# Kernel tuning notes

Measured on AMD Instinct MI355X. Metric: run time of the kernel, lower is better.

Reference implementation:

```python
import math
import jax, jax.numpy as jnp
from jax import lax

D_MODEL = 1024
BATCH = 2
SEQ = 8192
DEPTH = 4

N_MIXERS = 3
HEAD_DIM = 64
PLE_DIM = 256
D_FF = 4 * D_MODEL
NORM_EPS = 1e-6
NEG_INF = -1e30
Q_BLOCK = 128

REL_BUCKETS = 32
REL_MAX_DIST = 128
REL_HEADS = D_MODEL // HEAD_DIM

DA_HEADS = D_MODEL // (2 * HEAD_DIM)
DA_IN = 3 * D_MODEL

NSA_HEADS = D_MODEL // HEAD_DIM
NSA_KV_GROUPS = 4
NSA_GROUP_SIZE = NSA_HEADS // NSA_KV_GROUPS
NSA_CMP_LEN = 32
NSA_CMP_STRIDE = 16
NSA_CMP_HIDDEN = 256
NSA_SEL_LEN = 64
NSA_TOP_N = 16
NSA_WINDOW = 512
NSA_Q_CHUNK = 64
NSA_FORCE_SCORE = 1e4
NSA_KV_DIM = NSA_KV_GROUPS * HEAD_DIM
NSA_IN = NSA_HEADS * HEAD_DIM + 6 * NSA_KV_DIM + 3 * NSA_HEADS

FOX_HEADS = D_MODEL // HEAD_DIM
FOX_IN = 3 * D_MODEL + FOX_HEADS

N_DA = (DEPTH + 2) // 3
N_NSA = (DEPTH + 1) // 3
N_FOX = DEPTH // 3


def rmsnorm(x, g):
    xf = x.astype(jnp.float32)
    y = xf * lax.rsqrt(jnp.mean(xf * xf, axis=-1, keepdims=True) + NORM_EPS)
    return (y * g.astype(jnp.float32)).astype(x.dtype)


def t5_bucket(dist):
    n = jnp.maximum(dist, 0)
    max_exact = REL_BUCKETS // 2
    nf = jnp.maximum(n, 1).astype(jnp.float32)
    large = max_exact + (jnp.log(nf / max_exact) / math.log(REL_MAX_DIST / max_exact)
                         * (REL_BUCKETS - max_exact)).astype(jnp.int32)
    large = jnp.minimum(large, REL_BUCKETS - 1)
    return jnp.where(n < max_exact, n, large)


def masked_softmax(s, mask):
    s = jnp.where(mask, s.astype(jnp.float32), NEG_INF)
    return jnp.where(mask, jax.nn.softmax(s, axis=-1), 0.0)


def query_blocks(a, blk):
    B, S = a.shape[:2]
    return jnp.moveaxis(a.reshape(B, S // blk, blk, *a.shape[2:]), 1, 0)


def merge_blocks(o):
    o = jnp.moveaxis(o, 0, 1)
    return o.reshape(o.shape[0], -1, *o.shape[3:])


def diff_attention(h, w_in, lam, subln_g, w_out, rel_bias, lam_init):
    B, S, _ = h.shape
    q, k, v = jnp.split(h @ w_in, 3, axis=-1)
    q = q.reshape(B, S, DA_HEADS, 2, HEAD_DIM)
    k = k.reshape(B, S, DA_HEADS, 2, HEAD_DIM)
    v = v.reshape(B, S, DA_HEADS, 2 * HEAD_DIM)
    lf = lam.astype(jnp.float32)
    lam_full = jnp.exp(jnp.sum(lf[0] * lf[1])) - jnp.exp(jnp.sum(lf[2] * lf[3])) + lam_init
    scale = HEAD_DIM ** -0.5
    key_pos = jnp.arange(S)

    def block(args):
        qb, q0 = args
        t = q0 + jnp.arange(Q_BLOCK)
        dist = t[:, None] - key_pos[None, :]
        mask = dist >= 0
        bias = rel_bias[t5_bucket(dist)].astype(jnp.float32)
        bias = jnp.moveaxis(bias, -1, 0).reshape(DA_HEADS, 2, Q_BLOCK, S)
        s = jnp.einsum('bqhcd,bkhcd->bhcqk', qb, k).astype(jnp.float32) * scale + bias[None]
        pr = masked_softmax(s, mask)
        a = pr[:, :, 0] - lam_full * pr[:, :, 1]
        return jnp.einsum('bhqk,bkhe->bqhe', a.astype(v.dtype), v)

    starts = jnp.arange(S // Q_BLOCK) * Q_BLOCK
    o = merge_blocks(lax.map(block, (query_blocks(q, Q_BLOCK), starts)))
    o = rmsnorm(o, subln_g) * (1.0 - lam_init)
    return o.reshape(B, S, D_MODEL) @ w_out


def nsa_attention(h, w_in, cmp_pe, cmp_w1, cmp_w2, w_out, rel_bias):
    B, S, _ = h.shape
    G, R, hd, Qc = NSA_KV_GROUPS, NSA_GROUP_SIZE, HEAD_DIM, NSA_Q_CHUNK
    proj = h @ w_in
    nq = NSA_HEADS * hd
    q = proj[..., :nq].reshape(B, S, G, R, hd)
    kv = proj[..., nq:nq + 6 * NSA_KV_DIM].reshape(B, S, 6, G, hd)
    k_cmp, v_cmp, k_sel, v_sel, k_win, v_win = [kv[:, :, i] for i in range(6)]
    gates = jax.nn.sigmoid(proj[..., nq + 6 * NSA_KV_DIM:].reshape(B, S, G, R, 3))
    scale = hd ** -0.5

    n_cmp = (S - NSA_CMP_LEN) // NSA_CMP_STRIDE + 1
    tok = jnp.arange(n_cmp)[:, None] * NSA_CMP_STRIDE + jnp.arange(NSA_CMP_LEN)[None, :]

    def compress(a, pe, w1, w2):
        blk = a[:, tok] + pe[None, None, :, None, :]
        blk = jnp.moveaxis(blk, 3, 2).reshape(B, n_cmp, G, NSA_CMP_LEN * hd)
        return jax.nn.gelu(blk @ w1) @ w2

    kc = compress(k_cmp, cmp_pe[0], cmp_w1[0], cmp_w2[0])
    vc = compress(v_cmp, cmp_pe[1], cmp_w1[1], cmp_w2[1])
    cmp_start = jnp.arange(n_cmp) * NSA_CMP_STRIDE
    cmp_end = cmp_start + NSA_CMP_LEN - 1

    n_sel_blk = S // NSA_SEL_LEN
    n_top = min(NSA_TOP_N, n_sel_blk)
    sel_start = jnp.arange(n_sel_blk) * NSA_SEL_LEN
    overlap = ((cmp_start[:, None] < sel_start[None, :] + NSA_SEL_LEN)
               & (cmp_end[:, None] >= sel_start[None, :])).astype(jnp.float32)
    ks_blk = jnp.moveaxis(k_sel.reshape(B, n_sel_blk, NSA_SEL_LEN, G, hd), 3, 1)
    vs_blk = jnp.moveaxis(v_sel.reshape(B, n_sel_blk, NSA_SEL_LEN, G, hd), 3, 1)

    pad = ((0, 0), (NSA_WINDOW, 0), (0, 0), (0, 0))
    kw_pad = jnp.pad(k_win, pad)
    vw_pad = jnp.pad(v_win, pad)

    rel = rel_bias.reshape(REL_BUCKETS, G, R)
    b_idx = jnp.arange(B)[:, None, None, None]
    g_idx = jnp.arange(G)[None, :, None, None]
    j_blk = jnp.arange(n_sel_blk)
    K_sel = n_top * NSA_SEL_LEN

    def chunk(args):
        qc, gc, q0 = args
        t = q0 + jnp.arange(Qc)
        d_c = t[:, None] - cmp_end[None, :]
        m_c = d_c >= 0
        b_c = jnp.moveaxis(rel[t5_bucket(d_c)], (2, 3), (0, 1)).astype(jnp.float32)
        s_c = jnp.einsum('bqgrd,bngd->bgrqn', qc, kc).astype(jnp.float32) * scale + b_c
        p_c = masked_softmax(s_c, m_c)
        o_c = jnp.einsum('bgrqn,bngd->bqgrd', p_c.astype(vc.dtype), vc)
        imp = jnp.einsum('bgrqn,nj->bgqj', p_c, overlap)
        cur = t // NSA_SEL_LEN
        forced = (j_blk[None, :] == 0) | (j_blk[None, :] == cur[:, None]) | (j_blk[None, :] == cur[:, None] - 1)
        valid = sel_start[None, :] <= t[:, None]
        imp = jnp.where(valid, jnp.where(forced, NSA_FORCE_SCORE, imp), -1.0)
        _, sel = lax.top_k(imp, n_top)
        k_g = ks_blk[b_idx, g_idx, sel].reshape(B, G, Qc, K_sel, hd)
        v_g = vs_blk[b_idx, g_idx, sel].reshape(B, G, Qc, K_sel, hd)
        pos = (sel[..., None] * NSA_SEL_LEN + jnp.arange(NSA_SEL_LEN)).reshape(B, G, Qc, K_sel)
        d_s = t[None, None, :, None] - pos
        m_s = (d_s >= 0)[:, :, None]
        b_s = jnp.moveaxis(rel[t5_bucket(d_s), g_idx], -1, 2).astype(jnp.float32)
        s_s = jnp.einsum('bqgrd,bgqkd->bgrqk', qc, k_g).astype(jnp.float32) * scale + b_s
        p_s = masked_softmax(s_s, m_s)
        o_s = jnp.einsum('bgrqk,bgqkd->bqgrd', p_s.astype(v_g.dtype), v_g)
        kw = lax.dynamic_slice_in_dim(kw_pad, q0, NSA_WINDOW + Qc, axis=1)
        vw = lax.dynamic_slice_in_dim(vw_pad, q0, NSA_WINDOW + Qc, axis=1)
        w_pos = q0 - NSA_WINDOW + jnp.arange(NSA_WINDOW + Qc)
        d_w = t[:, None] - w_pos[None, :]
        m_w = (d_w >= 0) & (d_w < NSA_WINDOW) & (w_pos[None, :] >= 0)
        b_w = jnp.moveaxis(rel[t5_bucket(d_w)], (2, 3), (0, 1)).astype(jnp.float32)
        s_w = jnp.einsum('bqgrd,bkgd->bgrqk', qc, kw).astype(jnp.float32) * scale + b_w
        p_w = masked_softmax(s_w, m_w)
        o_w = jnp.einsum('bgrqk,bkgd->bqgrd', p_w.astype(vw.dtype), vw)
        return gc[..., 0:1] * o_c + gc[..., 1:2] * o_s + gc[..., 2:3] * o_w

    starts = jnp.arange(S // Qc) * Qc
    o = merge_blocks(lax.map(chunk, (query_blocks(q, Qc), query_blocks(gates, Qc), starts)))
    return o.reshape(B, S, D_MODEL) @ w_out


def forgetting_attention(h, w_in, b_f, w_out):
    B, S, _ = h.shape
    proj = h @ w_in
    q = proj[..., :D_MODEL].reshape(B, S, FOX_HEADS, HEAD_DIM)
    k = proj[..., D_MODEL:2 * D_MODEL].reshape(B, S, FOX_HEADS, HEAD_DIM)
    v = proj[..., 2 * D_MODEL:3 * D_MODEL].reshape(B, S, FOX_HEADS, HEAD_DIM)
    log_f = jax.nn.log_sigmoid((proj[..., 3 * D_MODEL:] + b_f).astype(jnp.float32))
    c = jnp.cumsum(log_f, axis=1)
    c_k = jnp.moveaxis(c, 1, 2)
    scale = HEAD_DIM ** -0.5
    key_pos = jnp.arange(S)

    def block(args):
        qb, cq, q0 = args
        t = q0 + jnp.arange(Q_BLOCK)
        mask = t[:, None] >= key_pos[None, :]
        decay = jnp.moveaxis(cq, 1, 2)[..., None] - c_k[:, :, None, :]
        s = jnp.einsum('bqhd,bkhd->bhqk', qb, k).astype(jnp.float32) * scale + decay
        pr = masked_softmax(s, mask)
        return jnp.einsum('bhqk,bkhd->bqhd', pr.astype(v.dtype), v)

    starts = jnp.arange(S // Q_BLOCK) * Q_BLOCK
    o = merge_blocks(lax.map(block, (query_blocks(q, Q_BLOCK), query_blocks(c, Q_BLOCK), starts)))
    return o.reshape(B, S, D_MODEL) @ w_out


def sqrelu_mlp(h, w1, w2):
    return jnp.square(jax.nn.relu(h @ w1)) @ w2


def setup_inputs(seed: int = 0) -> dict:
    key = jax.random.key(seed)
    ks = list(jax.random.split(key, 24))

    def nrm(i, shape, scale):
        return jax.random.normal(ks[i], shape, jnp.float32) * scale

    D = D_MODEL
    return {
        'x': nrm(0, (BATCH, SEQ, D), 1.0),
        'p': nrm(1, (DEPTH, BATCH, SEQ, PLE_DIM), 1.0),
        'rel_bias': nrm(2, (REL_BUCKETS, REL_HEADS), 0.5),
        'norm_g': 1.0 + nrm(3, (DEPTH, 4, D), 0.02),
        'mlp_w1': nrm(4, (DEPTH, D, D_FF), D ** -0.5),
        'mlp_w2': nrm(5, (DEPTH, D_FF, D), D_FF ** -0.5),
        'ple_w': nrm(6, (DEPTH, PLE_DIM, D), PLE_DIM ** -0.5),
        'ple_gate_w': nrm(7, (DEPTH, D, D), D ** -0.5),
        'da_w_in': nrm(8, (N_DA, D, DA_IN), D ** -0.5),
        'da_lambda': nrm(9, (N_DA, 4, HEAD_DIM), 0.1),
        'da_subln': 1.0 + nrm(10, (N_DA, 2 * HEAD_DIM), 0.02),
        'da_w_out': nrm(11, (N_DA, D, D), D ** -0.5),
        'nsa_w_in': nrm(12, (N_NSA, D, NSA_IN), D ** -0.5),
        'nsa_cmp_pe': nrm(13, (N_NSA, 2, NSA_CMP_LEN, HEAD_DIM), 0.1),
        'nsa_cmp_w1': nrm(14, (N_NSA, 2, NSA_CMP_LEN * HEAD_DIM, NSA_CMP_HIDDEN), (NSA_CMP_LEN * HEAD_DIM) ** -0.5),
        'nsa_cmp_w2': nrm(15, (N_NSA, 2, NSA_CMP_HIDDEN, HEAD_DIM), NSA_CMP_HIDDEN ** -0.5),
        'nsa_w_out': nrm(16, (N_NSA, D, D), D ** -0.5),
        'fox_w_in': nrm(17, (N_FOX, D, FOX_IN), D ** -0.5),
        'fox_b_f': 3.0 + nrm(18, (N_FOX, FOX_HEADS), 1.0),
        'fox_w_out': nrm(19, (N_FOX, D, D), D ** -0.5),
    }


def reference(x, p, rel_bias, norm_g, mlp_w1, mlp_w2, ple_w, ple_gate_w,
              da_w_in, da_lambda, da_subln, da_w_out,
              nsa_w_in, nsa_cmp_pe, nsa_cmp_w1, nsa_cmp_w2, nsa_w_out,
              fox_w_in, fox_b_f, fox_w_out):
    ia, ib, ic = 0, 0, 0
    for i in range(DEPTH):
        g = norm_g[i]
        h = rmsnorm(x, g[0])
        kind = i % N_MIXERS
        if kind == 0:
# ... rest of the reference not shown
```

## Files before the change

### kernel.hip

```cpp
#include <hip/hip_runtime.h>
#include <hip/hip_cooperative_groups.h>
#include <cstdio>
#include <cstdint>
namespace cg = cooperative_groups;
#ifndef REP_PK
#define REP_PK -1
#endif
#ifndef REP_LAYER
#define REP_LAYER -1
#endif
#ifndef EXTRA_SYNC
#define EXTRA_SYNC 0
#endif
#ifndef ONE_LAUNCH
#define ONE_LAUNCH 1
#endif
__device__ __forceinline__ int otid() { int t = (int)threadIdx.x; asm volatile("" : "+v"(t)); return t; }
template <class T> __device__ __forceinline__ T* oq(T* p) { asm volatile("" : "+s"(p)); return p; }
__device__ __forceinline__ int oqi(int v) { asm volatile("" : "+s"(v)); return v; }
namespace pg8 {
#define PG8_LAS __attribute__((address_space(3)))
typedef unsigned short bf16_t;
typedef short bf16x8 __attribute__((ext_vector_type(8)));
typedef float f32x4 __attribute__((ext_vector_type(4)));
// ... 202 lines not shown
};
template <int ACT  > struct EpiAct {
    static constexpr bool PERM = true, AFTER_DRAIN = false;
    bf16_t* O; int ld;
    __device__ __forceinline__ void operator()(const f32x4 (&acc)[2][2][4][2], const Unit& u, int wr, int wc, int fr, int fq) const {
        PG8_FOR8({ if (ACT == 1) { _Pragma("unroll") for (int i = 0; i < 4; ++i) { const float a = fmaxf(v0[i], 0.f), b = fmaxf(v1[i], 0.f); v0[i] = a * a; v1[i] = b * b; } }
            *(u32x4*)(O + (unsigned)(((unsigned)u.pm * BM + lrow) * ld + u.pn * BM + lcol)) = pack8(v0, v1); })
    }
};
struct EpiGate {
    static constexpr bool PERM = true, AFTER_DRAIN = false;
    float* X; const bf16_t* PW;
    __device__ __forceinline__ void operator()(const f32x4 (&acc)[2][2][4][2], const Unit& u, int wr, int wc, int fr, int fq) const {
        PG8_FOR8({ const unsigned off = ((unsigned)u.pm * BM + lrow) * 1024 + u.pn * BM + lcol; float* xp = X + off;
            const u32x4 pw = *(const u32x4*)(PW + off); f32x4 x0 = *(const f32x4*)xp, x1 = *(const f32x4*)(xp + 4);
            x0[0] += sigmoidf_(v0[0]) * __uint_as_float(pw.x << 16); x0[1] += sigmoidf_(v0[1]) * __uint_as_float(pw.x & 0xffff0000u);
            x0[2] += sigmoidf_(v0[2]) * __uint_as_float(pw.y << 16); x0[3] += sigmoidf_(v0[3]) * __uint_as_float(pw.y & 0xffff0000u);
            x1[0] += sigmoidf_(v1[0]) * __uint_as_float(pw.z << 16); x1[1] += sigmoidf_(v1[1]) * __uint_as_float(pw.z & 0xffff0000u);
            x1[2] += sigmoidf_(v1[2]) * __uint_as_float(pw.w << 16); x1[3] += sigmoidf_(v1[3]) * __uint_as_float(pw.w & 0xffff0000u);
            *(f32x4*)xp = x0; *(f32x4*)(xp + 4) = x1; })
    }
};
struct EpiNsaA {
    static constexpr bool PERM = true, AFTER_DRAIN = false;
    bf16_t *QH, *QL, *KH, *KL; float qscale;
    __device__ __forceinline__ void operator()(const f32x4 (&acc)[2][2][4][2], const Unit& u, int wr, int wc, int fr, int fq) const {
        const int pn = u.pn;
        PG8_FOR8({ const unsigned row = (unsigned)u.pm * BM + lrow; u32x4 h, l;
            if (pn < 4) { split8(v0 * qscale, v1 * qscale, h, l); const unsigned off = row * 1024 + pn * 256 + lcol; *(u32x4*)(QH + off) = h; *(u32x4*)(QL + off) = l; }
            else { split8(v0, v1, h, l); const unsigned b = row >> 13, s = row & 8191; const int g = lcol >> 6, d = lcol & 63;
                const unsigned off = ((b * 4 + g) * 8192 + s) * 64 + d; *(u32x4*)(KH + off) = h; *(u32x4*)(KL + off) = l; } })
    }
};
struct EpiNsaB {
    static constexpr bool PERM = true, AFTER_DRAIN = false;
    bf16_t *VC, *KS, *KW; float* GATE;
    __device__ __forceinline__ void operator()(const f32x4 (&acc)[2][2][4][2], const Unit& u, int wr, int wc, int fr, int fq) const {
        const int pn = u.pn;
        PG8_FOR8({ const unsigned row = (unsigned)u.pm * BM + lrow;
            if (pn == 0) { const unsigned b = row >> 13, s = row & 8191; const int g = lcol >> 6, d = lcol & 63; *(u32x4*)(VC + ((b * 4 + g) * 8192 + s) * 64 + d) = pack8(v0, v1); }
            else if (pn == 1) { const unsigned b = row >> 13, s = row & 8191; const unsigned g = lcol >> 6, d = lcol & 63;
                *(u32x4*)(KS + (((((b * 4 + g) * 128 + (s >> 6)) * 2 + ((s >> 5) & 1)) * 4 + (d >> 4)) * 512 + ((((d >> 3) & 1) * 32 + (s & 31)) * 8))) = pack8(v0, v1); }
            else if (pn == 2) { *(u32x4*)(KW + row * 256 + lcol) = pack8(v0, v1); }
            else if (lcol < 48) { f32x4 o0, o1; _Pragma("unroll") for (int i = 0; i < 4; ++i) { o0[i] = sigmoidf_(v0[i]); o1[i] = sigmoidf_(v1[i]); }
                *(f32x4*)(GATE + row * 48 + lcol) = o0; *(f32x4*)(GATE + row * 48 + lcol + 4) = o1; } })
    }
};
}
namespace fa {
using pg8::bf16_t; using pg8::bf16x8; using pg8::f32x4; using pg8::u32x4; using pg8::u32x2;
typedef float f32x16 __attribute__((ext_vector_type(16)));
#define LAS __attribute__((address_space(3)))
constexpr int ROWB = 144;
constexpr int L_K0 = 0, L_K1 = 9216, L_V0 = 18432, L_V1 = 36864, L_B0 = 55296, L_B1 = 55552, L_TAB = 55808, L_END = 56320;
constexpr float NEGV = -1e30f;
__device__ __forceinline__ int crow(int r, int hi) { return (r & 3) + 8 * (r >> 2) + 4 * hi; }
__device__ __forceinline__ float ex2(float v) { return __builtin_amdgcn_exp2f(v); }
__device__ __forceinline__ bf16x8 packp(const f32x16& p, int s) {
    u32x4 w; w.x = pg8::cvt_pk_bf16(p[8 * s + 0], p[8 * s + 1]); w.y = pg8::cvt_pk_bf16(p[8 * s + 2], p[8 * s + 3]);
    w.z = pg8::cvt_pk_bf16(p[8 * s + 4], p[8 * s + 5]); w.w = pg8::cvt_pk_bf16(p[8 * s + 6], p[8 * s + 7]); return __builtin_bit_cast(bf16x8, w);
}
struct FlashArgs {
    const bf16_t* Q; int ldq;
    const bf16_t* K; int ldk;
    const bf16_t* Vt; int ldv;
    int q0, t_lo, t_hi, pa, pb, window;
    const float* kbias;
    const float* tab;
    bf16_t* O; int ldo;
    const float* gate; int ldg;
};
__device__ __forceinline__ float xhalf_max(float m) { auto rr = __builtin_amdgcn_permlane32_swap(__float_as_uint(m), __float_as_uint(m), false, false); return fmaxf(__uint_as_float(rr[0]), __uint_as_float(rr[1])); }
#define FA_GK(t) do { kreg = *(const u32x4*)(a.K + (size_t)(64 * (t) + srow) * a.ldk + sch * 8); } while (0)
#define FA_GV(t) do { _Pragma("unroll") for (int i_ = 0; i_ < NVB; ++i_) vreg[i_] = *(const u32x4*)(a.Vt + (size_t)(srow + 64 * i_) * a.ldv + 64 * (t) + sch * 8); \
    if (BIAS == 1) { if (tid < 16) breg = *(const f32x4*)(a.kbias + 64 * (t) + 4 * tid); } } while (0)
#define FA_SK(b_) do { *(LAS u32x4*)(lds + ((b_) ? L_K1 : L_K0) + srow * ROWB + sch * 16) = kreg; } while (0)
#define FA_SV(b_) do { _Pragma("unroll") for (int i_ = 0; i_ < NVB; ++i_) *(LAS u32x4*)(lds + ((b_) ? L_V1 : L_V0) + (srow + 64 * i_) * ROWB + sch * 16) = vreg[i_]; \
    if (BIAS == 1) { if (tid < 16) *(LAS f32x4*)(lds + ((b_) ? L_B1 : L_B0) + 16 * tid) = breg; } } while (0)
template <int DV, int BIAS, bool MAIN, int DIR>
__device__ __forceinline__ void fa_iter(LAS unsigned char* lds, const FlashArgs& a, const int t, const int tid, const int srow, const int sch, const int r32, const int hi, const int qw0, const int qpos,
                                        const bf16x8 (&qf)[4], f32x16 (&o)[DV / 32], f32x16& c0, f32x16& c1, float& m_run, float& l_run, bool& cur_needed, u32x4& kreg, u32x4 (&vreg)[DV / 64], f32x4& breg) {
    constexpr int NVB = DV / 64, NDB = DV / 32;
    const LAS float* tabL = (const LAS float*)(lds + L_TAB);
    const int t1 = t + DIR, t2 = t + 2 * DIR;
    const bool hk = MAIN || (t2 >= a.t_lo && t2 <= a.t_hi), hv = MAIN || (t1 >= a.t_lo && t1 <= a.t_hi);
    if (hk) FA_GK(t2);
    if (hv) FA_GV(t1);
    bool nn = MAIN;
    if (!MAIN) { if (hv) { const int minp = a.pa * (64 * t1) + a.pb, maxp = minp + a.pa * 63; nn = (minp <= qw0 + 31) && (maxp > qw0 - a.window); } }
    const bool cn = MAIN || cur_needed;
    bool skip_b2 = false;
    if (cn) {
        if (BIAS == 1) {
            const LAS unsigned char* bb = lds + ((t & 1) ? L_B1 : L_B0);
#pragma unroll
            for (int g = 0; g < 4; ++g) { const f32x4 b0 = *(const LAS f32x4*)(bb + (8 * g + 4 * hi) * 4), b1 = *(const LAS f32x4*)(bb + (32 + 8 * g + 4 * hi) * 4);
#pragma unroll
                for (int i = 0; i < 4; ++i) { c0[4 * g + i] += b0[i]; c1[4 * g + i] += b1[i]; } }
        }
        if (!MAIN) {
            const int minpos = a.pa * (64 * t) + a.pb, maxpos = minpos + a.pa * 63;
            const bool full = (maxpos <= qw0) && (minpos > qw0 + 31 - a.window);
            const bool nearb = (BIAS == 2) && (maxpos >= qw0 - 127);
            if (!full || nearb) {
#pragma unroll
                for (int r = 0; r < 16; ++r) { const int kv = crow(r, hi); const int d0_ = qpos - (minpos + a.pa * kv), d1_ = d0_ - 32 * a.pa;
                    if (BIAS == 2) { c0[r] += tabL[min(max(d0_, 0), 127)]; c1[r] += tabL[min(max(d1_, 0), 127)]; }
                    if (d0_ < 0 || d0_ >= a.window) c0[r] = NEGV;
                    if (d1_ < 0 || d1_ >= a.window) c1[r] = NEGV; }
            }
        }
        float mx = fmaxf(c0[0], c1[0]);
#pragma unroll
        for (int r = 1; r < 16; ++r) mx = fmaxf(mx, fmaxf(c0[r], c1[r]));
        mx = xhalf_max(mx);
        const bool real = m_run > -1e29f, seen = mx > -1e29f;
        if (DIR < 0) skip_b2 = !__any(!real || mx > -150.f);
        if (__any(real ? (mx > 8.f) : seen)) {
            const float dl = real ? fmaxf(mx, 0.f) : (seen ? mx : 0.f);
            const float al = real ? ex2(-dl) : 0.f;
            m_run = real ? (m_run + dl) : (seen ? mx : m_run);
            l_run *= al;
#pragma unroll
// ... 42 lines not shown
    if (hv) FA_SV((t + 1) & 1);
    __syncthreads();
    if (nn) { c0 = n0; c1 = n1; }
    cur_needed = nn;
}
template <int DV, int BIAS, int OUT, int DIR = 1>
__device__ __forceinline__ void flash_unit_reg(LAS unsigned char* lds, const FlashArgs& a) {
    const int tid = otid(), lane = tid & 63, wid = __builtin_amdgcn_readfirstlane(tid >> 6), r32 = lane & 31, hi = lane >> 5;
    const int srow = tid >> 3, sch = tid & 7;
    constexpr int NVB = DV / 64, NDB = DV / 32;
    u32x4 kreg, vreg[NVB]; f32x4 breg = (f32x4){0.f, 0.f, 0.f, 0.f};
    const int tfirst = (DIR > 0) ? a.t_lo : a.t_hi;
    FA_GK(tfirst);
    if (BIAS == 2) { if (tid < 128) *(LAS float*)(lds + L_TAB + 4 * tid) = a.tab[tid]; }
    bf16x8 qf[4];
#pragma unroll
    for (int d0 = 0; d0 < 4; ++d0) qf[d0] = *(const bf16x8*)(a.Q + (size_t)(32 * wid + r32) * a.ldq + 16 * d0 + 8 * hi);
    FA_SK(tfirst & 1);
    __syncthreads();
    const int qw0 = a.q0 + 32 * wid, qpos = qw0 + r32;
    float m_run = NEGV, l_run = 0.f;
    f32x16 o[NDB], c0, c1;
#pragma unroll
    for (int i = 0; i < NDB; ++i)
#pragma unroll
        for (int r = 0; r < 16; ++r) o[i][r] = 0.f;
#pragma unroll
    for (int r = 0; r < 16; ++r) { c0[r] = 0.f; c1[r] = 0.f; }
    bool cur_needed = false;
    int tm0, tm1;
    { const int lim = (BIAS == 2) ? (a.q0 - 128) : a.q0;
      const int num = lim - a.pb - 63 * a.pa;
      int tl = (num >= 0) ? (num / (64 * a.pa)) - 1 : -1;
      tl = min(tl, a.t_hi - 2);
      int tf = a.t_lo;
      if (a.window < (1 << 29)) { const int x = a.q0 + 255 - a.window - a.pb; if (x >= 0) tf = max(tf, x / (64 * a.pa) + 1); }
      tm0 = tf + 1; tm1 = tl + 1;
      if (tm1 < tm0) { tm0 = a.t_hi + 1; tm1 = tm0; } }
    if (DIR > 0) {
        int t = a.t_lo - 1;
        for (; t < tm0 && t <= a.t_hi; ++t) fa_iter<DV, BIAS, false, 1>(lds, a, t, tid, srow, sch, r32, hi, qw0, qpos, qf, o, c0, c1, m_run, l_run, cur_needed, kreg, vreg, breg);
        for (; t < tm1; ++t) fa_iter<DV, BIAS, true, 1>(lds, a, t, tid, srow, sch, r32, hi, qw0, qpos, qf, o, c0, c1, m_run, l_run, cur_needed, kreg, vreg, breg);
        for (; t <= a.t_hi; ++t) fa_iter<DV, BIAS, false, 1>(lds, a, t, tid, srow, sch, r32, hi, qw0, qpos, qf, o, c0, c1, m_run, l_run, cur_needed, kreg, vreg, breg);
    } else {
        const int tfull = (a.q0 - a.pb - 63 * a.pa >= 0) ? (a.q0 - a.pb - 63 * a.pa) / (64 * a.pa) : -1;
        int t = a.t_hi + 1;
        for (; t > tfull && t >= a.t_lo; --t) fa_iter<DV, BIAS, false, -1>(lds, a, t, tid, srow, sch, r32, hi, qw0, qpos, qf, o, c0, c1, m_run, l_run, cur_needed, kreg, vreg, breg);
        for (; t >= a.t_lo + 2; --t) fa_iter<DV, BIAS, true, -1>(lds, a, t, tid, srow, sch, r32, hi, qw0, qpos, qf, o, c0, c1, m_run, l_run, cur_needed, kreg, vreg, breg);
        for (; t >= a.t_lo; --t) fa_iter<DV, BIAS, false, -1>(lds, a, t, tid, srow, sch, r32, hi, qw0, qpos, qf, o, c0, c1, m_run, l_run, cur_needed, kreg, vreg, breg);
    }
    const float l_tot = l_run + __shfl_xor(l_run, 32);
    float inv = (m_run > -1e29f) ? 1.0f / l_tot : 0.f;
    if (OUT == 1) inv *= a.gate[(size_t)(32 * wid + r32) * a.ldg];
    bf16_t* orow = a.O + (size_t)(32 * wid + r32) * a.ldo;
#pragma unroll
    for (int db = 0; db < NDB; ++db)
#pragma unroll
        for (int g = 0; g < 4; ++g) { u32x2 w; w.x = pg8::cvt_pk_bf16(o[db][4 * g] * inv, o[db][4 * g + 1] * inv); w.y = pg8::cvt_pk_bf16(o[db][4 * g + 2] * inv, o[db][4 * g + 3] * inv);
            *(u32x2*)(orow + 32 * db + 8 * g + 4 * hi) = w; }
}
#undef FA_GK
#undef FA_GV
#undef FA_SK
#undef FA_SV
__device__ __forceinline__ void glds16(const void* gsrc, unsigned lds_dst) { unsigned keep;
    asm volatile("s_mov_b32 %0, m0\n\ts_mov_b32 m0, %2\n\ts_nop 0\n\tglobal_load_lds_dwordx4 %1, off\n\ts_mov_b32 m0, %0" : "=&s"(keep) : "v"(gsrc), "s"(lds_dst) : "memory"); }
__device__ __forceinline__ void glds4(const void* gsrc, unsigned lds_dst) { unsigned keep;
    asm volatile("s_mov_b32 %0, m0\n\ts_mov_b32 m0, %2\n\ts_nop 0\n\tglobal_load_lds_dword %1, off\n\ts_mov_b32 m0, %0" : "=&s"(keep) : "v"(gsrc), "s"(lds_dst) : "memory"); }
constexpr int D_K = 0, D_V = 32768, D_B = 32768 + 4 * 16384, D_TAB = D_B + 4 * 256, D_END = D_TAB + 512;
template <int DV, int BIAS, int OUT>
__device__ __forceinline__ void flash_unit(LAS unsigned char* lds, const FlashArgs& a) {
    const int tid = otid(), lane = tid & 63, wid = __builtin_amdgcn_readfirstlane(tid >> 6), r32 = lane & 31, hi = lane >> 5;
    constexpr int NVB = DV / 64, NDB = DV / 32, VSLOT = DV * 128, NP = 1 + NVB + (BIAS == 1 ? 1 : 0);
    static_assert(NP == 2 || NP == 3, "counted waits are written for 2 or 3 DMA pieces per wave and tile");
    const int drow = lane >> 3, dchunk = (lane & 7) ^ (((8 * wid + drow) >> 1) & 7);
    const bf16_t* ksrc = a.K + (size_t)(8 * wid + drow) * a.ldk + dchunk * 8;
    const bf16_t* vsrc = a.Vt + (size_t)(8 * wid + drow) * a.ldv + dchunk * 8;
    const unsigned lds0 = (unsigned)(__UINTPTR_TYPE__)lds;
#define FA_ISSUE(t_, s_) do { const unsigned so_ = (unsigned)__builtin_amdgcn_readfirstlane(s_); \
        glds16(ksrc + (size_t)(64 * (t_)) * a.ldk, (unsigned)__builtin_amdgcn_readfirstlane((int)(lds0 + D_K + so_ * 8192 + wid * 1024))); \
        _Pragma("unroll") for (int i_ = 0; i_ < NVB; ++i_) glds16(vsrc + (size_t)(64 * i_) * a.ldv + 64 * (t_), (unsigned)__builtin_amdgcn_readfirstlane((int)(lds0 + D_V + so_ * VSLOT + (wid + 8 * i_) * 1024))); \
        if (BIAS == 1) glds4(a.kbias + 64 * (t_) + lane, (unsigned)__builtin_amdgcn_readfirstlane((int)(lds0 + D_B + so_ * 256))); } while (0)
    int s_cur = 0;
    FA_ISSUE(a.t_lo, 0);
    if (a.t_lo + 1 <= a.t_hi) FA_ISSUE(a.t_lo + 1, 1);
    if (a.t_lo + 2 <= a.t_hi) FA_ISSUE(a.t_lo + 2, 2);
    if (BIAS == 2) { if (tid < 128) *(LAS float*)(lds + D_TAB + 4 * tid) = a.tab[tid]; }
    bf16x8 qf[4];
#pragma unroll
    for (int d0 = 0; d0 < 4; ++d0) qf[d0] = *(const bf16x8*)(a.Q + (size_t)(32 * wid + r32) * a.ldq + 16 * d0 + 8 * hi);
    asm volatile("" : "+v"(qf[0]), "+v"(qf[1]), "+v"(qf[2]), "+v"(qf[3]));
    asm volatile("s_waitcnt vmcnt(0) lgkmcnt(0)" ::: "memory");
    __builtin_amdgcn_s_barrier();
    asm volatile("" ::: "memory");
    const int qw0 = a.q0 + 32 * wid, qpos = qw0 + r32;
    float m_run = NEGV, l_run = 0.f;
    f32x16 o[NDB];
#pragma unroll
    for (int i = 0; i < NDB; ++i)
#pragma unroll
        for (int r = 0; r < 16; ++r) o[i][r] = 0.f;
    const LAS float* tabL = (const LAS float*)(lds + D_TAB);
    const int sw0 = ((r32 >> 1) & 7), sw1 = (((32 + r32) >> 1) & 7);
    for (int t = a.t_lo; t <= a.t_hi; ++t) {
        if (t + 2 <= a.t_hi) { if (NP == 3) asm volatile("s_waitcnt vmcnt(3)" ::: "memory"); else asm volatile("s_waitcnt vmcnt(2)" ::: "memory"); }
        else asm volatile("s_waitcnt vmcnt(0)" ::: "memory");
        asm volatile("s_waitcnt lgkmcnt(0)" ::: "memory");
        __builtin_amdgcn_s_barrier();
        asm volatile("" ::: "memory");
        const int s_nn = (s_cur + 3) & 3;
        if (t + 3 <= a.t_hi) FA_ISSUE(t + 3, s_nn);
        const int minpos = a.pa * (64 * t) + a.pb, maxpos = minpos + a.pa * 63;
// ... 583 lines not shown
            tr_job(args.in[IN_W1] + (size_t)layer * DM * DFF, DM, DFF, 0, DFF, DFF, W1T, DM, 0, 0, 0, scr, gw, ngw, lane);
            tr_job(args.in[IN_W2] + (size_t)layer * DFF * DM, DFF, DM, 0, DM, DM, W2T, DFF, 0, 0, 0, scr, gw, ngw, lane);
            tr_job(args.in[IN_GATEW] + (size_t)layer * DM * DM, DM, DM, 0, DM, DM, WGT, DM, 0, 0, 0, scr, gw, ngw, lane);
            tr_job(args.in[IN_PLEW] + (size_t)layer * 256 * DM, 256, DM, 0, DM, DM, WPT, 256, 0, 0, 0, scr, gw, ngw, lane);
            if (kind == 0) { const float* wi = args.in[IN_DAIN] + (size_t)mi * DM * 3072;
                tr_job(args.in[IN_DAOUT] + (size_t)mi * DM * DM, DM, DM, 0, DM, DM, WOT, DM, 0, 0, 0, scr, gw, ngw, lane);
                tr_job(wi, DM, 3072, 0, 2048, 2048, WIN, DM, 0, 0, 0, scr, gw, ngw, lane);
                tr_job(wi, DM, 3072, 2048, 1024, 1024, WVT, DM, 0, 0, 0, scr, gw, ngw, lane);
            } else if (kind == 2) { const float* wi = args.in[IN_FOXIN] + (size_t)mi * DM * 3088;
                tr_job(args.in[IN_FOXOUT] + (size_t)mi * DM * DM, DM, DM, 0, DM, DM, WOT, DM, 0, 0, 0, scr, gw, ngw, lane);
                tr_job(wi, DM, 3088, 0, 2048, 2048, WIN, DM, 0, 0, 0, scr, gw, ngw, lane);
                tr_job(wi, DM, 3088, 3072, 16, 256, WIN, DM, 2048, 0, 0, scr, gw, ngw, lane);
                tr_job(wi, DM, 3088, 2048, 1024, 1024, WVT, DM, 0, 0, 0, scr, gw, ngw, lane);
            } else { const float* wi = args.in[IN_NSAIN] + (size_t)mi * DM * 2608;
                tr_job(args.in[IN_NSAOUT] + (size_t)mi * DM * DM, DM, DM, 0, DM, DM, WOT, DM, 0, 0, 0, scr, gw, ngw, lane);
                tr_job(wi, DM, 2608, 0, 1280, 1280, WIN, 3072, 0, 0, 0, scr, gw, ngw, lane);
                tr_job(wi, DM, 2608, 0, 1280, 1280, WIN, 3072, 0, 1024, 1, scr, gw, ngw, lane);
                tr_job(wi, DM, 2608, 0, 1280, 1280, WIN, 3072, 0, 2048, 0, scr, gw, ngw, lane);
                tr_job(wi, DM, 2608, 1280, 256, 256, WB, DM, 0, 0, 0, scr, gw, ngw, lane);
                tr_job(wi, DM, 2608, 1536, 256, 256, WB, DM, 256, 0, 0, scr, gw, ngw, lane);
                tr_job(wi, DM, 2608, 2048, 256, 256, WB, DM, 512, 0, 0, scr, gw, ngw, lane);
                tr_job(wi, DM, 2608, 2560, 48, 256, WB, DM, 768, 0, 0, scr, gw, ngw, lane);
                tr_job(wi, DM, 2608, 1792, 256, 256, WVT, DM, 0, 0, 0, scr, gw, ngw, lane);
                tr_job(wi, DM, 2608, 2304, 256, 256, WVT, DM, 256, 0, 0, scr, gw, ngw, lane);
                const float* cw1 = args.in[IN_NSAW1] + (size_t)mi * 2 * 2048 * 256; const float* cw2 = args.in[IN_NSAW2] + (size_t)mi * 2 * 256 * 64;
                tr_job(cw1, 2048, 256, 0, 256, 256, CW1, 2048, 0, 0, 0, scr, gw, ngw, lane);
                tr_job(cw1, 2048, 256, 0, 256, 256, CW1 + 524288, 2048, 0, 0, 1, scr, gw, ngw, lane);
                tr_job(cw1 + 2048 * 256, 2048, 256, 0, 256, 256, CW1 + 2 * 524288, 2048, 0, 0, 0, scr, gw, ngw, lane);
                tr_job(cw2, 256, 64, 0, 64, 64, CW2, 256, 0, 0, 0, scr, gw, ngw, lane);
                tr_job(cw2, 256, 64, 0, 64, 64, CW2 + 16384, 256, 0, 0, 1, scr, gw, ngw, lane);
                tr_job(cw2 + 256 * 64, 256, 64, 0, 64, 64, CW2 + 2 * 16384, 256, 0, 0, 0, scr, gw, ngw, lane);
                const float* pe = args.in[IN_NSAPE] + (size_t)mi * 2 * 2048;
                for (int task = gw; task < 256; task += ngw) { const int which = task >> 7, kc = (task >> 2) & 31, cc = task & 3; const float* w = cw1 + (size_t)which * 2048 * 256 + (size_t)(64 * kc) * 256 + 64 * cc + lane;
                    const float* pp = pe + which * 2048 + 64 * kc; float s = 0.f;
                    for (int k = 0; k < 64; ++k) s += pp[k] * w[(size_t)k * 256];
                    C1P[(which * 32 + kc) * 256 + 64 * cc + lane] = s; }
            }
            { const f32x4* src = (const f32x4*)(args.in[IN_P] + (size_t)layer * MTOK * 256); u32x4* dstp = (u32x4*)PB;
              for (int i = bx * NTHREADS + tid; i < MTOK * 256 / 8; i += G * NTHREADS) { const f32x4 a = src[2 * i], b = src[2 * i + 1]; dstp[i] = pg8::pack8(a, b); } }
            norm_rows<0>(layer == 0 ? args.in[IN_X] : (const float*)X, X, (const bf16_t*)nullptr, nullptr, ng, XH, kind == 1 ? H3 : (bf16_t*)nullptr, gw, ngw, lane);
        } break;
        case PK_INPROJ: if (PH_ON(PK_INPROJ)) {
            if (kind == 1) {
                pg8::EpiNsaA EA{QH, QL, KIH, KIL, QSCALE}; run_gemm(lds, H3, WIN, MTOK, 1280, 3072, EA);
                pg8::EpiNsaB EB{VCI, KSb, KWb, GATE}; run_gemm(lds, XH, WB, MTOK, 1024, DM, EB);
                pg8::EpiVt EV{VTn, MTOK, 256}; run_gemm(lds, WVT, XH, 512, MTOK, DM, EV, 128);
            } else {
                pg8::EpiQK EQ{QK, LF, args.in[IN_FOXB] + (size_t)mi * 16, QSCALE}; run_gemm(lds, XH, WIN, MTOK, kind == 2 ? 2304 : 2048, DM, EQ);
                pg8::EpiVt EV{VT, MTOK, 0}; run_gemm(lds, WVT, XH, 1024, MTOK, DM, EV);
            }
        } break;
        case PK_MIX1: if (PH_ON(PK_MIX1)) { TIDL
            if (kind == 0) {
                fa::AttnOrder ord{vcu, G}; int bh, qb;
                for (int i = 0; ord.next(i, bh, qb); ++i) { const int b = bh >> 4, sh = bh & 15; fa::FlashArgs a;
                    a.Q = QK + ((size_t)b * SEQ + 256 * qb) * 2048 + sh * 64; a.ldq = 2048; a.K = QK + (size_t)b * SEQ * 2048 + 1024 + sh * 64; a.ldk = 2048;
                    a.Vt = VT + (size_t)((sh >> 1) * 128) * MTOK + (size_t)b * SEQ; a.ldv = MTOK; a.q0 = 256 * qb; a.t_lo = 0; a.t_hi = 4 * qb + 3; a.pa = 1; a.pb = 0; a.window = 1 << 30;
                    a.kbias = nullptr; a.tab = TAB + sh * 128; a.O = OD + ((size_t)b * SEQ + 256 * qb) * 2048 + sh * 128; a.ldo = 2048; a.gate = nullptr; a.ldg = 0;
                    FLASH_DA<128, 2, 0>(lds, a); }
            } else if (kind == 2) {
                if (vcu < 32) { const int b = vcu >> 4, h = vcu & 15; const float* src = LF + ((size_t)b * SEQ + 16 * tid) * 16 + h; float v[16];
#pragma unroll
                    for (int i = 0; i < 16; ++i) v[i] = src[(size_t)i * 16];
#pragma unroll
                    for (int i = 1; i < 16; ++i) v[i] += v[i - 1];
                    float incl = v[15];
#pragma unroll
                    for (int o = 1; o < 64; o <<= 1) { const float tmp = __shfl_up(incl, o); if (lane >= o) incl += tmp; }
                    LAS float* wt = (LAS float*)lds;
                    if (lane == 63) wt[wave] = incl;
                    __syncthreads();
                    float off = incl - v[15];
                    for (int w = 0; w < wave; ++w) off += wt[w];
                    f32x4* dst = (f32x4*)(KBIAS + (size_t)(b * 16 + h) * SEQ + 16 * tid);
#pragma unroll
                    for (int q = 0; q < 4; ++q) { f32x4 ov; ov[0] = -(off + v[4 * q]) * LOG2E; ov[1] = -(off + v[4 * q + 1]) * LOG2E; ov[2] = -(off + v[4 * q + 2]) * LOG2E; ov[3] = -(off + v[4 * q + 3]) * LOG2E; dst[q] = ov; }
                    __syncthreads(); }
            } else {
                for (int u = vcu; u < 256; u += G) { const int which = u >> 7, bg = (u >> 4) & 7, n0 = 32 * (u & 15);
                    if (which == 0) fa::nsa_compress_unit<true>(lds, bg, n0, KIH, KIL, CW1, CW1 + 524288, CW2, CW2 + 16384, C1P, KCH, KCL, VCT);
                    else fa::nsa_compress_unit<false>(lds, bg, n0, VCI, nullptr, CW1 + 2 * 524288, nullptr, CW2 + 2 * 16384, nullptr, C1P + 32 * 256, KCH, KCL, VCT); }
            }
        } break;
        case PK_MIX2: if (PH_ON(PK_MIX2)) { TIDL
            if (kind == 0) {
                const float* lamp = args.in[IN_DALAM] + (size_t)mi * 256; const float lam_init = 0.8f - 0.6f * expf(-0.3f * (float)layer);
                const float lam = expf(wave_sum(lamp[lane] * lamp[64 + lane])) - expf(wave_sum(lamp[128 + lane] * lamp[192 + lane])) + lam_init;
                const float* sg = args.in[IN_DASUB] + (size_t)mi * 128; const int hd = lane >> 3, e0 = (lane & 7) * 16;
                float gsc[16];
#pragma unroll
                for (int i = 0; i < 16; ++i) gsc[i] = sg[e0 + i] * (1.f - lam_init);
                for (int m = gw; m < MTOK; m += ngw) { const bf16_t* p0 = OD + (size_t)m * 2048 + (2 * hd) * 128 + e0; const bf16_t* p1 = p0 + 128;
                    const u32x4 a0 = *(const u32x4*)p0, a1 = *(const u32x4*)(p0 + 8), b0 = *(const u32x4*)p1, b1 = *(const u32x4*)(p1 + 8);
                    const unsigned aw[8] = {a0.x, a0.y, a0.z, a0.w, a1.x, a1.y, a1.z, a1.w}, bw[8] = {b0.x, b0.y, b0.z, b0.w, b1.x, b1.y, b1.z, b1.w};
                    float v[16]; float s = 0.f;
#pragma unroll
                    for (int i = 0; i < 8; ++i) { v[2 * i] = __uint_as_float(aw[i] << 16) - lam * __uint_as_float(bw[i] << 16); v[2 * i + 1] = __uint_as_float(aw[i] & 0xffff0000u) - lam * __uint_as_float(bw[i] & 0xffff0000u);
                        s += v[2 * i] * v[2 * i] + v[2 * i + 1] * v[2 * i + 1]; }
                    s += __shfl_xor(s, 1); s += __shfl_xor(s, 2); s += __shfl_xor(s, 4);
                    const float r = rsqrtf(s * (1.f / 128.f) + NORM_EPS);
                    u32x4 o0, o1; o0.x = pk2(v[0] * r * gsc[0], v[1] * r * gsc[1]); o0.y = pk2(v[2] * r * gsc[2], v[3] * r * gsc[3]); o0.z = pk2(v[4] * r * gsc[4], v[5] * r * gsc[5]); o0.w = pk2(v[6] * r * gsc[6], v[7] * r * gsc[7]);
                    o1.x = pk2(v[8] * r * gsc[8], v[9] * r * gsc[9]); o1.y = pk2(v[10] * r * gsc[10], v[11] * r * gsc[11]); o1.z = pk2(v[12] * r * gsc[12], v[13] * r * gsc[13]); o1.w = pk2(v[14] * r * gsc[14], v[15] * r * gsc[15]);
                    bf16_t* op = O_DF + (size_t)m * DM + hd * 128 + e0; *(u32x4*)op = o0; *(u32x4*)(op + 8) = o1; }
            } else if (kind == 2) {
                fa::AttnOrder ord{vcu, G}; int bh, qb;
                for (int i = 0; ord.next(i, bh, qb); ++i) { const int b = bh >> 4, h = bh & 15; fa::FlashArgs a;
                    a.Q = QK + ((size_t)b * SEQ + 256 * qb) * 2048 + h * 64; a.ldq = 2048; a.K = QK + (size_t)b * SEQ * 2048 + 1024 + h * 64; a.ldk = 2048;
                    a.Vt = VT + (size_t)(h * 64) * MTOK + (size_t)b * SEQ; a.ldv = MTOK; a.q0 = 256 * qb; a.t_lo = 0; a.t_hi = 4 * qb + 3; a.pa = 1; a.pb = 0; a.window = 1 << 30;
                    a.kbias = KBIAS + (size_t)(b * 16 + h) * SEQ; a.tab = nullptr; a.O = O_DF + ((size_t)b * SEQ + 256 * qb) * DM + h * 64; a.ldo = DM; a.gate = nullptr; a.ldg = 0;
                    FLASH_FOX<64, 1, 0, -1>(lds, a); }
            } else {
                fa::AttnOrder ord{vcu, G}; int bh, qb;
                for (int br = 0; br < 2; ++br)
                    for (int i = 0; ord.next(i, bh, qb); ++i) { const int b = bh >> 4, h = bh & 15, g = h >> 2, q0 = 256 * qb; fa::FlashArgs a; const size_t tok0 = (size_t)b * SEQ + q0;
                        a.Q = QH + tok0 * DM + h * 64; a.ldq = DM; a.q0 = q0; a.tab = TAB + h * 128; a.kbias = nullptr; a.ldo = DM; a.ldg = 48;
                        if (br == 0) { a.K = KCH + (size_t)(b * 4 + g) * 512 * 64; a.ldk = 64; a.Vt = VCT + (size_t)(b * 4 + g) * 64 * 512; a.ldv = 512; a.t_lo = 0; a.t_hi = min(7, (q0 + 224) >> 10); a.pa = 16; a.pb = 31; a.window = 1 << 30;
                            a.O = OC + tok0 * DM + h * 64; a.gate = GATE + tok0 * 48 + h * 3 + 0; }
                        else { a.K = KWb + (size_t)b * SEQ * 256 + g * 64; a.ldk = 256; a.Vt = VTn + (size_t)(256 + g * 64) * MTOK + (size_t)b * SEQ; a.ldv = MTOK; a.t_lo = max(0, q0 - 511) >> 6; a.t_hi = (q0 + 255) >> 6; a.pa = 1; a.pb = 0; a.window = 512;
                            a.O = OW + tok0 * DM + h * 64; a.gate = GATE + tok0 * 48 + h * 3 + 2; }
                        FLASH_NSA<64, 2, 1>(lds, a); }
                for (int u = vcu; u < 2048; u += G) { const int b = u >> 10, g = (u >> 8) & 3, qblk = u & 255; fa::nsa_importance_unit(lds, b, g, qblk, QH, QL, KCH, KCL, TAB, SEL); }
            }
        } break;
        case PK_MIX3: if (PH_ON(PK_MIX3)) { fa::nsa_selected_phase(lds, gw, ngw, QH, KSb, VTn, SEL, TAB, GATE, OC, OW, O_N); } break;
        case PK_OUTPROJ: if (PH_ON(PK_OUTPROJ)) { pg8::EpiAct<0> E{Y, DM}; run_gemm(lds, Omix, WOT, MTOK, DM, DM, E); } break;
        case PK_NORMB: if (PH_ON(PK_NORMB)) { TIDL norm_rows<1>(X, X, Y, ng + DM, ng + 2 * DM, XH, nullptr, gw, ngw, lane); } break;
        case PK_UP: if (PH_ON(PK_UP)) { pg8::EpiAct<1> E{U, DFF}; run_gemm(lds, XH, W1T, MTOK, DFF, DM, E); } break;
        case PK_DOWN: if (PH_ON(PK_DOWN)) { pg8::EpiAct<0> E{Y, DM}; run_gemm(lds, U, W2T, MTOK, DM, DFF, E); } break;
        case PK_NORMC: if (PH_ON(PK_NORMC)) { TIDL norm_rows<2>(X, X, Y, ng + 3 * DM, nullptr, XH, nullptr, gw, ngw, lane);
                        pg8::EpiAct<0> E2{PW, DM}; run_gemm(lds, PB, WPT, MTOK, DM, 256, E2); } break;
        case PK_GATE: if (PH_ON(PK_GATE)) { pg8::EpiGate E{X, PW}; run_gemm(lds, XH, WGT, MTOK, DM, DM, E); } break;
        default: break;
        }
#if REP_PK >= 0
        if (pk == REP_PK && (REP_LAYER < 0 || layer == REP_LAYER) && rep_done == 0) { rep_done = 1; xcd_barrier(xbar); --ph; continue; }
        rep_done = 0;
#endif
        if (ph + 1 < args.ph_hi) {
            if (first_seam) { first_seam = false; __syncthreads(); grid.sync(); }
            else xcd_barrier(xbar);
#if EXTRA_SYNC > 0
            for (int es = 0; es < EXTRA_SYNC; ++es) xcd_barrier(xbar);
#endif
        }
    }
}

extern "C" void kernel_launch(void* const* d_in, const int* in_sizes, int n_in, void* d_out, int out_size, void* d_ws, size_t ws_size, hipStream_t stream) {
    static int grid = 0;
    if (grid == 0) {
        if (n_in != 20 || out_size != MTOK * DM || ws_size < WS_END) { fprintf(stderr, "kernel_launch: unexpected shapes (n_in %d, out %d, ws %zu)\n", n_in, out_size, ws_size); grid = -1; return; }
        int dev = 0, cus = 0, per_cu = 0;
        hipGetDevice(&dev); hipDeviceGetAttribute(&cus, hipDeviceAttributeMultiprocessorCount, dev);
        if (hipFuncSetAttribute((const void*)trunk_fwd, hipFuncAttributeMaxDynamicSharedMemorySize, LDS_BYTES) != hipSuccess) { fprintf(stderr, "kernel_launch: hipFuncSetAttribute failed\n"); grid = -1; return; }
        hipOccupancyMaxActiveBlocksPerMultiprocessor(&per_cu, (const void*)trunk_fwd, NTHREADS, LDS_BYTES);
        (void)hipGetLastError();
// ... 18 lines not shown
```

Measured before the change: 5.546 ms.

## Fuse differential-attention combine and subln norm into flash epilogue via LDS stash

The two sub-head flash passes of each differential-attention head now run back to back in the same workgroup. The first pass stashes its normalized output in LDS, and the second pass combines it with its own output (a - lam*b), applies the RMS sub-norm with its gain and scale, and writes the final bf16 result directly. This removes the separate MIX2 pass and the global write and read of the intermediate OD buffer. The work schedule also changes to pair query blocks per CU for balance. In exchange, each unit runs two attention passes serially, and LDS use grows past the earlier layout end.

```diff
diff --git a/kernel.hip b/kernel.hip
--- a/kernel.hip
+++ b/kernel.hip
@@ -278,6 +278,7 @@
 typedef float f32x16 __attribute__((ext_vector_type(16)));
 #define LAS __attribute__((address_space(3)))
 constexpr int ROWB = 144;
+constexpr int L_STASH = 57344;
 constexpr int L_K0 = 0, L_K1 = 9216, L_V0 = 18432, L_V1 = 36864, L_B0 = 55296, L_B1 = 55552, L_TAB = 55808, L_END = 56320;
 constexpr float NEGV = -1e30f;
 __device__ __forceinline__ int crow(int r, int hi) { return (r & 3) + 8 * (r >> 2) + 4 * hi; }
@@ -295,6 +296,7 @@
     const float* tab;
     bf16_t* O; int ldo;
     const float* gate; int ldg;
+    float lam, oscale; const float* sg;
 };
 __device__ __forceinline__ float xhalf_max(float m) { auto rr = __builtin_amdgcn_permlane32_swap(__float_as_uint(m), __float_as_uint(m), false, false); return fmaxf(__uint_as_float(rr[0]), __uint_as_float(rr[1])); }
 #define FA_GK(t) do { kreg = *(const u32x4*)(a.K + (size_t)(64 * (t) + srow) * a.ldk + sch * 8); } while (0)
@@ -443,12 +445,40 @@
     const float l_tot = l_run + __shfl_xor(l_run, 32);
     float inv = (m_run > -1e29f) ? 1.0f / l_tot : 0.f;
     if (OUT == 1) inv *= a.gate[(size_t)(32 * wid + r32) * a.ldg];
-    bf16_t* orow = a.O + (size_t)(32 * wid + r32) * a.ldo;
-#pragma unroll
-    for (int db = 0; db < NDB; ++db)
-#pragma unroll
-        for (int g = 0; g < 4; ++g) { u32x2 w; w.x = pg8::cvt_pk_bf16(o[db][4 * g] * inv, o[db][4 * g + 1] * inv); w.y = pg8::cvt_pk_bf16(o[db][4 * g + 2] * inv, o[db][4 * g + 3] * inv);
-            *(u32x2*)(orow + 32 * db + 8 * g + 4 * hi) = w; }
+    if (OUT == 2) {
+        LAS unsigned char* st = lds + L_STASH + (32 * wid + r32) * (DV * 2);
+#pragma unroll
+        for (int db = 0; db < NDB; ++db)
+#pragma unroll
+            for (int g = 0; g < 4; ++g) { u32x2 w; w.x = pg8::cvt_pk_bf16(o[db][4 * g] * inv, o[db][4 * g + 1] * inv); w.y = pg8::cvt_pk_bf16(o[db][4 * g + 2] * inv, o[db][4 * g + 3] * inv);
+                *(LAS u32x2*)(st + (32 * db + 8 * g + 4 * hi) * 2) = w; }
+    } else if (OUT == 3) {
+        const LAS unsigned char* st = lds + L_STASH + (32 * wid + r32) * (DV * 2);
+        float ss = 0.f;
+#pragma unroll
+        for (int db = 0; db < NDB; ++db)
+#pragma unroll
+            for (int g = 0; g < 4; ++g) { const u32x2 s0 = *(const LAS u32x2*)(st + (32 * db + 8 * g + 4 * hi) * 2);
+                const float a0 = __uint_as_float(s0.x << 16), a1 = __uint_as_float(s0.x & 0xffff0000u), a2 = __uint_as_float(s0.y << 16), a3 = __uint_as_float(s0.y & 0xffff0000u);
+                o[db][4 * g] = a0 - a.lam * (o[db][4 * g] * inv); o[db][4 * g + 1] = a1 - a.lam * (o[db][4 * g + 1] * inv); o[db][4 * g + 2] = a2 - a.lam * (o[db][4 * g + 2] * inv); o[db][4 * g + 3] = a3 - a.lam * (o[db][4 * g + 3] * inv);
+                ss += (o[db][4 * g] * o[db][4 * g] + o[db][4 * g + 1] * o[db][4 * g + 1]) + (o[db][4 * g + 2] * o[db][4 * g + 2] + o[db][4 * g + 3] * o[db][4 * g + 3]); }
+        { auto rr = __builtin_amdgcn_permlane32_swap(__float_as_uint(ss), __float_as_uint(ss), false, false); ss = __uint_as_float(rr[0]) + __uint_as_float(rr[1]); }
+        const float rn = rsqrtf(ss * (1.0f / DV) + 1e-6f) * a.oscale;
+        bf16_t* orow = a.O + (size_t)(32 * wid + r32) * a.ldo;
+#pragma unroll
+        for (int db = 0; db < NDB; ++db)
+#pragma unroll
+            for (int g = 0; g < 4; ++g) { const f32x4 gg = *(const f32x4*)(a.sg + 32 * db + 8 * g + 4 * hi);
+                u32x2 w; w.x = pg8::cvt_pk_bf16(o[db][4 * g] * rn * gg[0], o[db][4 * g + 1] * rn * gg[1]); w.y = pg8::cvt_pk_bf16(o[db][4 * g + 2] * rn * gg[2], o[db][4 * g + 3] * rn * gg[3]);
+                *(u32x2*)(orow + 32 * db + 8 * g + 4 * hi) = w; }
+    } else {
+        bf16_t* orow = a.O + (size_t)(32 * wid + r32) * a.ldo;
+#pragma unroll
+        for (int db = 0; db < NDB; ++db)
+#pragma unroll
+            for (int g = 0; g < 4; ++g) { u32x2 w; w.x = pg8::cvt_pk_bf16(o[db][4 * g] * inv, o[db][4 * g + 1] * inv); w.y = pg8::cvt_pk_bf16(o[db][4 * g + 2] * inv, o[db][4 * g + 3] * inv);
+                *(u32x2*)(orow + 32 * db + 8 * g + 4 * hi) = w; }
+    }
 }
 #undef FA_GK
 #undef FA_GV
@@ -1138,12 +1168,17 @@
         } break;
         case PK_MIX1: if (PH_ON(PK_MIX1)) { TIDL
             if (kind == 0) {
-                fa::AttnOrder ord{vcu, G}; int bh, qb;
-                for (int i = 0; ord.next(i, bh, qb); ++i) { const int b = bh >> 4, sh = bh & 15; fa::FlashArgs a;
-                    a.Q = QK + ((size_t)b * SEQ + 256 * qb) * 2048 + sh * 64; a.ldq = 2048; a.K = QK + (size_t)b * SEQ * 2048 + 1024 + sh * 64; a.ldk = 2048;
-                    a.Vt = VT + (size_t)((sh >> 1) * 128) * MTOK + (size_t)b * SEQ; a.ldv = MTOK; a.q0 = 256 * qb; a.t_lo = 0; a.t_hi = 4 * qb + 3; a.pa = 1; a.pb = 0; a.window = 1 << 30;
-                    a.kbias = nullptr; a.tab = TAB + sh * 128; a.O = OD + ((size_t)b * SEQ + 256 * qb) * 2048 + sh * 128; a.ldo = 2048; a.gate = nullptr; a.ldg = 0;
-                    FLASH_DA<128, 2, 0>(lds, a); }
+                const float* lamp = args.in[IN_DALAM] + (size_t)mi * 256; const float lam_init = 0.8f - 0.6f * expf(-0.3f * (float)layer);
+                const float lam = expf(wave_sum(lamp[lane] * lamp[64 + lane])) - expf(wave_sum(lamp[128 + lane] * lamp[192 + lane])) + lam_init;
+                for (int i = 0; i < 2 || G != 256; ++i) { int bh8, qb;
+                    if (G == 256) { const int s_ = vcu & 15; bh8 = vcu >> 4; qb = (i == 0) ? 31 - s_ : s_; } else { const int u = vcu + i * G; if (u >= 512) break; bh8 = u >> 5; qb = 31 - (u & 31); }
+                    const int b = bh8 >> 3, h = bh8 & 7;
+                    for (int c = 0; c < 2; ++c) { const int sh = 2 * h + c; fa::FlashArgs a;
+                        a.Q = QK + ((size_t)b * SEQ + 256 * qb) * 2048 + sh * 64; a.ldq = 2048; a.K = QK + (size_t)b * SEQ * 2048 + 1024 + sh * 64; a.ldk = 2048;
+                        a.Vt = VT + (size_t)(h * 128) * MTOK + (size_t)b * SEQ; a.ldv = MTOK; a.q0 = 256 * qb; a.t_lo = 0; a.t_hi = 4 * qb + 3; a.pa = 1; a.pb = 0; a.window = 1 << 30;
+                        a.kbias = nullptr; a.tab = TAB + sh * 128; a.O = O_DF + ((size_t)b * SEQ + 256 * qb) * DM + h * 128; a.ldo = DM; a.gate = nullptr; a.ldg = 0;
+                        a.lam = lam; a.oscale = 1.f - lam_init; a.sg = args.in[IN_DASUB] + (size_t)mi * 128;
+                        if (c == 0) fa::flash_unit_reg<128, 2, 2>(lds, a); else fa::flash_unit_reg<128, 2, 3>(lds, a); } }
             } else if (kind == 2) {
                 if (vcu < 32) { const int b = vcu >> 4, h = vcu & 15; const float* src = LF + ((size_t)b * SEQ + 16 * tid) * 16 + h; float v[16];
 #pragma unroll
@@ -1170,24 +1205,6 @@
         } break;
         case PK_MIX2: if (PH_ON(PK_MIX2)) { TIDL
             if (kind == 0) {
-                const float* lamp = args.in[IN_DALAM] + (size_t)mi * 256; const float lam_init = 0.8f - 0.6f * expf(-0.3f * (float)layer);
-                const float lam = expf(wave_sum(lamp[lane] * lamp[64 + lane])) - expf(wave_sum(lamp[128 + lane] * lamp[192 + lane])) + lam_init;
-                const float* sg = args.in[IN_DASUB] + (size_t)mi * 128; const int hd = lane >> 3, e0 = (lane & 7) * 16;
-                float gsc[16];
-#pragma unroll
-                for (int i = 0; i < 16; ++i) gsc[i] = sg[e0 + i] * (1.f - lam_init);
-                for (int m = gw; m < MTOK; m += ngw) { const bf16_t* p0 = OD + (size_t)m * 2048 + (2 * hd) * 128 + e0; const bf16_t* p1 = p0 + 128;
-                    const u32x4 a0 = *(const u32x4*)p0, a1 = *(const u32x4*)(p0 + 8), b0 = *(const u32x4*)p1, b1 = *(const u32x4*)(p1 + 8);
-                    const unsigned aw[8] = {a0.x, a0.y, a0.z, a0.w, a1.x, a1.y, a1.z, a1.w}, bw[8] = {b0.x, b0.y, b0.z, b0.w, b1.x, b1.y, b1.z, b1.w};
-                    float v[16]; float s = 0.f;
-#pragma unroll
-                    for (int i = 0; i < 8; ++i) { v[2 * i] = __uint_as_float(aw[i] << 16) - lam * __uint_as_float(bw[i] << 16); v[2 * i + 1] = __uint_as_float(aw[i] & 0xffff0000u) - lam * __uint_as_float(bw[i] & 0xffff0000u);
-                        s += v[2 * i] * v[2 * i] + v[2 * i + 1] * v[2 * i + 1]; }
-                    s += __shfl_xor(s, 1); s += __shfl_xor(s, 2); s += __shfl_xor(s, 4);
-                    const float r = rsqrtf(s * (1.f / 128.f) + NORM_EPS);
-                    u32x4 o0, o1; o0.x = pk2(v[0] * r * gsc[0], v[1] * r * gsc[1]); o0.y = pk2(v[2] * r * gsc[2], v[3] * r * gsc[3]); o0.z = pk2(v[4] * r * gsc[4], v[5] * r * gsc[5]); o0.w = pk2(v[6] * r * gsc[6], v[7] * r * gsc[7]);
-                    o1.x = pk2(v[8] * r * gsc[8], v[9] * r * gsc[9]); o1.y = pk2(v[10] * r * gsc[10], v[11] * r * gsc[11]); o1.z = pk2(v[12] * r * gsc[12], v[13] * r * gsc[13]); o1.w = pk2(v[14] * r * gsc[14], v[15] * r * gsc[15]);
-                    bf16_t* op = O_DF + (size_t)m * DM + hd * 128 + e0; *(u32x4*)op = o0; *(u32x4*)(op + 8) = o1; }
             } else if (kind == 2) {
                 fa::AttnOrder ord{vcu, G}; int bh, qb;
                 for (int i = 0; ord.next(i, bh, qb); ++i) { const int b = bh >> 4, h = bh & 15; fa::FlashArgs a;
```

Result: no change. 5.492 ms (-1.0%).
